# Kernel tuning notes

Measured on AMD Instinct MI355X. Metric: run time of the kernel, lower is better.

Reference implementation:

```python
"""Hybrid decoder trunk: 4 layers of an interleaved + parallel hybrid with Hymba-style meta tokens.

Even layers: RG-LRU (Griffin) and chunked gated linear attention (GLA) run as parallel head
groups behind one combined input projection and one output projection. Odd layers: multi-head
latent attention (DeepSeek-V3 MLA) with a decoupled rotary key. Every branch is gated
Mamba-block style by a SiLU path of its own width. Pre-RMSNorm, plain residual adds, final RMSNorm.

Inputs : x (BATCH, SEQ, D_MODEL) float32, positions (BATCH, SEQ) int32, learned parameters.
Output : (BATCH, SEQ, D_MODEL); the 16 prepended meta tokens are dropped.
"""
import jax, jax.numpy as jnp
from jax import lax
import numpy as np

D_MODEL = 1024
BATCH = 8
SEQ = 2048
DEPTH = 4

N_META = 16
EPS = 1e-6
RNN_WIDTH = D_MODEL
RNN_BLOCKS = 8
RNN_BLOCK = RNN_WIDTH // RNN_BLOCKS
CONV_WIDTH = 4
RGLRU_C = 8.0
GLA_HEADS = 4
GLA_DK = D_MODEL // 2 // GLA_HEADS
GLA_DV = D_MODEL // GLA_HEADS
GLA_GATE_RANK = 16
GLA_TAU = 16.0
GLA_CHUNK = 64
MLA_HEADS = 16
MLA_NOPE = 64
MLA_ROPE = 32
MLA_V = 64
MLA_Q_RANK = D_MODEL // 2
MLA_KV_RANK = D_MODEL // 4
ROPE_BASE = 10000.0
Q_BLOCK = 128

N_AB = (DEPTH + 1) // 2
N_C = DEPTH // 2

EVEN_SPLITS = (RNN_WIDTH, RNN_WIDTH, GLA_HEADS * GLA_DK, GLA_HEADS * GLA_DK,
               GLA_HEADS * GLA_DV, GLA_GATE_RANK, GLA_HEADS * GLA_DV)
EVEN_IN = sum(EVEN_SPLITS)
EVEN_MIX = RNN_WIDTH + GLA_HEADS * GLA_DV
ODD_SPLITS = (MLA_Q_RANK, MLA_KV_RANK, MLA_ROPE, MLA_HEADS * MLA_V)
ODD_IN = sum(ODD_SPLITS)
ODD_MIX = MLA_HEADS * MLA_V


def _split(t, sizes):
    idx = np.cumsum(sizes)[:-1].tolist()
    return jnp.split(t, idx, axis=-1)


def rmsnorm(x, g):
    xf = x.astype(jnp.float32)
    y = xf * lax.rsqrt(jnp.mean(xf * xf, axis=-1, keepdims=True) + EPS)
    return (y * g.astype(jnp.float32)).astype(x.dtype)


def apply_rope(x, cos, sin):
    xf = x.astype(jnp.float32)
    x1, x2 = jnp.split(xf, 2, axis=-1)
    return jnp.concatenate([x1 * cos - x2 * sin, x2 * cos + x1 * sin], axis=-1).astype(x.dtype)


def causal_conv(x, w, b):
    T = x.shape[1]
    xp = jnp.pad(x, ((0, 0), (CONV_WIDTH - 1, 0), (0, 0)))
    y = xp[:, 0:T] * w[0]
    for k in range(1, CONV_WIDTH):
        y = y + xp[:, k:k + T] * w[k]
    return y + b


def rglru(x, gate_a_w, gate_a_b, gate_x_w, gate_x_b, lam):
    B, T, _ = x.shape
    xf = x.astype(jnp.float32)
    xb = xf.reshape(B, T, RNN_BLOCKS, RNN_BLOCK)
    r = jax.nn.sigmoid(jnp.einsum('btgi,gij->btgj', xb, gate_a_w.astype(jnp.float32)).reshape(B, T, RNN_WIDTH)
                       + gate_a_b.astype(jnp.float32))
    i = jax.nn.sigmoid(jnp.einsum('btgi,gij->btgj', xb, gate_x_w.astype(jnp.float32)).reshape(B, T, RNN_WIDTH)
                       + gate_x_b.astype(jnp.float32))
    log_a = -RGLRU_C * r * jax.nn.softplus(-lam.astype(jnp.float32))
    a = jnp.exp(log_a)
    u = jnp.sqrt(-jnp.expm1(2.0 * log_a)) * (i * xf)

    def combine(e1, e2):
        a1, b1 = e1
        a2, b2 = e2
        return a1 * a2, a2 * b1 + b2

    _, h = lax.associative_scan(combine, (a, u), axis=1)
    return h.astype(x.dtype)


def gla_chunked(q, k, v, log_alpha):
    B, T, H, DK = q.shape
    DV = v.shape[-1]
    dtype = v.dtype
    pad = (-N_META) % GLA_CHUNK
    padf = lambda t: jnp.pad(t.astype(jnp.float32), ((0, 0), (pad, 0), (0, 0), (0, 0)))
    q, k, v, la = padf(q), padf(k), padf(v), padf(log_alpha)
    Tp = T + pad
    N = Tp // GLA_CHUNK

    def chunks(t):
        return t.reshape(B, N, GLA_CHUNK, H, t.shape[-1]).transpose(1, 0, 3, 2, 4)

    q, k, v, la = chunks(q), chunks(k), chunks(v), chunks(la)
    b = jnp.cumsum(la, axis=3)
    b_last = b[:, :, :, -1:, :]
    q_dec = q * jnp.exp(b)
    k_inv = k * jnp.exp(-b)
    k_end = k * jnp.exp(b_last - b)
    causal = jnp.tril(jnp.ones((GLA_CHUNK, GLA_CHUNK), dtype=bool))
    s = jnp.where(causal, jnp.einsum('nbhcd,nbhsd->nbhcs', q_dec, k_inv), 0.0)
    o_intra = jnp.einsum('nbhcs,nbhse->nbhce', s, v)

    def step(S, inp):
        qd, ke, vv, bl = inp
        o = jnp.einsum('bhcd,bhde->bhce', qd, S)
        S = jnp.exp(bl)[:, :, 0, :, None] * S + jnp.einsum('bhcd,bhce->bhde', ke, vv)
        return S, o

    S0 = jnp.zeros((B, H, DK, DV), jnp.float32)
    _, o_inter = lax.scan(step, S0, (q_dec, k_end, v, b_last))
    o = (o_intra + o_inter).transpose(1, 0, 3, 2, 4).reshape(B, Tp, H, DV)[:, pad:]
    return o.astype(dtype)


def ab_mixer(h, w_in, conv_w, conv_b, gate_a_w, gate_a_b, gate_x_w, gate_x_b, lam,
             alpha_w, alpha_b, gla_norm, w_out):
    B, T, _ = h.shape
    xa, ga, q, k, v, ad, gb = _split(h @ w_in, EVEN_SPLITS)
    ya = rglru(causal_conv(xa, conv_w, conv_b), gate_a_w, gate_a_b, gate_x_w, gate_x_b, lam)
    ya = ya * jax.nn.silu(ga)
    q = q.reshape(B, T, GLA_HEADS, GLA_DK) * (GLA_DK ** -0.5)
    k = k.reshape(B, T, GLA_HEADS, GLA_DK)
    v = v.reshape(B, T, GLA_HEADS, GLA_DV)
    log_alpha = jax.nn.log_sigmoid((ad @ alpha_w + alpha_b).astype(jnp.float32)) / GLA_TAU
    log_alpha = log_alpha.reshape(B, T, GLA_HEADS, GLA_DK)
    ob = rmsnorm(gla_chunked(q, k, v, log_alpha), gla_norm).reshape(B, T, GLA_HEADS * GLA_DV)
    ob = ob * jax.nn.silu(gb)
    return jnp.concatenate([ya, ob], axis=-1) @ w_out


def causal_mla_attention(q_nope, q_rope, k_nope, k_rope, v):
    T = q_nope.shape[1]
    Tp = -(-T // Q_BLOCK) * Q_BLOCK
    padt = lambda t: jnp.pad(t, ((0, 0), (0, Tp - T)) + ((0, 0),) * (t.ndim - 2))
    q_nope, q_rope, k_nope, k_rope, v = map(padt, (q_nope, q_rope, k_nope, k_rope, v))
    scale = (MLA_NOPE + MLA_ROPE) ** -0.5
    outs = []
    for n in range(Tp // Q_BLOCK):
        q0, q1 = n * Q_BLOCK, (n + 1) * Q_BLOCK
        s = (jnp.einsum('bqhd,bkhd->bhqk', q_nope[:, q0:q1], k_nope[:, :q1])
             + jnp.einsum('bqhr,bkr->bhqk', q_rope[:, q0:q1], k_rope[:, :q1]))
        s = s.astype(jnp.float32) * scale
        qi = jnp.arange(q0, q1)[:, None]
        ki = jnp.arange(q1)[None, :]
        s = jnp.where(ki <= qi, s, -jnp.inf)
        p = jax.nn.softmax(s, axis=-1).astype(v.dtype)
        outs.append(jnp.einsum('bhqk,bkhd->bqhd', p, v[:, :q1]))
    return jnp.concatenate(outs, axis=1)[:, :T]


def mla_mixer(h, w_in, q_norm, w_q_up, kv_norm, w_kv_up, w_out, cos, sin):
    B, T, _ = h.shape
    cq, ckv, k_rope, gate = _split(h @ w_in, ODD_SPLITS)
    q = (rmsnorm(cq, q_norm) @ w_q_up).reshape(B, T, MLA_HEADS, MLA_NOPE + MLA_ROPE)
    q_nope, q_rope = q[..., :MLA_NOPE], q[..., MLA_NOPE:]
    kv = (rmsnorm(ckv, kv_norm) @ w_kv_up).reshape(B, T, MLA_HEADS, MLA_NOPE + MLA_V)
    k_nope, v = kv[..., :MLA_NOPE], kv[..., MLA_NOPE:]
    q_rope = apply_rope(q_rope, cos[:, :, None, :], sin[:, :, None, :])
    k_rope = apply_rope(k_rope, cos, sin)
    o = causal_mla_attention(q_nope, q_rope, k_nope, k_rope, v).reshape(B, T, ODD_MIX)
    return (o * jax.nn.silu(gate)) @ w_out


def setup_inputs(seed: int = 0) -> dict:
    key = jax.random.key(seed)
    ks = iter(jax.random.split(key, 32))
    nrm = lambda shape, scale: jax.random.normal(next(ks), shape, jnp.float32) * scale
    u = jax.random.uniform(next(ks), (N_AB, RNN_WIDTH), jnp.float32, 0.9, 0.999)
    s = u ** (1.0 / RGLRU_C)
    lam = jnp.log(s) - jnp.log1p(-s)
    return {
        "x": nrm((BATCH, SEQ, D_MODEL), 1.0),
        "positions": jnp.broadcast_to(jnp.arange(SEQ, dtype=jnp.int32)[None], (BATCH, SEQ)),
        "meta_tokens": nrm((N_META, D_MODEL), 1.0),
        "ab_norm": 1.0 + nrm((N_AB, D_MODEL), 0.1),
        "ab_w_in": nrm((N_AB, D_MODEL, EVEN_IN), D_MODEL ** -0.5),
        "ab_conv_w": nrm((N_AB, CONV_WIDTH, RNN_WIDTH), CONV_WIDTH ** -0.5),
        "ab_conv_b": nrm((N_AB, RNN_WIDTH), 0.01),
        "ab_gate_a_w": nrm((N_AB, RNN_BLOCKS, RNN_BLOCK, RNN_BLOCK), RNN_BLOCK ** -0.5),
        "ab_gate_a_b": nrm((N_AB, RNN_WIDTH), 0.01),
        "ab_gate_x_w": nrm((N_AB, RNN_BLOCKS, RNN_BLOCK, RNN_BLOCK), RNN_BLOCK ** -0.5),
        "ab_gate_x_b": nrm((N_AB, RNN_WIDTH), 0.01),
        "ab_lru_lambda": lam,
        "ab_alpha_w": nrm((N_AB, GLA_GATE_RANK, GLA_HEADS * GLA_DK), GLA_GATE_RANK ** -0.5),
        "ab_alpha_b": nrm((N_AB, GLA_HEADS * GLA_DK), 0.1),
        "ab_gla_norm": 1.0 + nrm((N_AB, GLA_DV), 0.1),
        "ab_w_out": nrm((N_AB, EVEN_MIX, D_MODEL), EVEN_MIX ** -0.5),
        "c_norm": 1.0 + nrm((N_C, D_MODEL), 0.1),
        "c_w_in": nrm((N_C, D_MODEL, ODD_IN), D_MODEL ** -0.5),
        "c_q_norm": 1.0 + nrm((N_C, MLA_Q_RANK), 0.1),
        "c_w_q_up": nrm((N_C, MLA_Q_RANK, MLA_HEADS * (MLA_NOPE + MLA_ROPE)), MLA_Q_RANK ** -0.5),
        "c_kv_norm": 1.0 + nrm((N_C, MLA_KV_RANK), 0.1),
        "c_w_kv_up": nrm((N_C, MLA_KV_RANK, MLA_HEADS * (MLA_NOPE + MLA_V)), MLA_KV_RANK ** -0.5),
        "c_w_out": nrm((N_C, ODD_MIX, D_MODEL), ODD_MIX ** -0.5),
        "final_norm": 1.0 + nrm((D_MODEL,), 0.1),
    }


def reference(x, positions, meta_tokens, ab_norm, ab_w_in, ab_conv_w, ab_conv_b, ab_gate_a_w,
              ab_gate_a_b, ab_gate_x_w, ab_gate_x_b, ab_lru_lambda, ab_alpha_w, ab_alpha_b,
              ab_gla_norm, ab_w_out, c_norm, c_w_in, c_q_norm, c_w_q_up, c_kv_norm, c_w_kv_up,
              c_w_out, final_norm):
    B = x.shape[0]
    meta = jnp.broadcast_to(meta_tokens.astype(x.dtype)[None], (B, N_META, D_MODEL))
    h = jnp.concatenate([meta, x], axis=1)
    meta_pos = jnp.broadcast_to(jnp.arange(N_META, dtype=positions.dtype)[None], (B, N_META))
    pos = jnp.concatenate([meta_pos, positions + N_META], axis=1)
    inv_freq = ROPE_BASE ** (-jnp.arange(0, MLA_ROPE, 2, dtype=jnp.float32) / MLA_ROPE)
    ang = pos.astype(jnp.float32)[..., None] * inv_freq
    cos, sin = jnp.cos(ang), jnp.sin(ang)
    for layer in range(DEPTH):
        j = layer // 2
        if layer % 2 == 0:
            h = h + ab_mixer(rmsnorm(h, ab_norm[j]), ab_w_in[j], ab_conv_w[j], ab_conv_b[j],
                             ab_gate_a_w[j], ab_gate_a_b[j], ab_gate_x_w[j], ab_gate_x_b[j],
                             ab_lru_lambda[j], ab_alpha_w[j], ab_alpha_b[j], ab_gla_norm[j],
                             ab_w_out[j])
        else:
            h = h + mla_mixer(rmsnorm(h, c_norm[j]), c_w_in[j], c_q_norm[j], c_w_q_up[j],
                              c_kv_norm[j], c_w_kv_up[j], c_w_out[j], cos, sin)
    h = rmsnorm(h, final_norm)
    return h[:, N_META:]
```

## Files before the change

### kernel.hip

```cpp
#include <hip/hip_runtime.h>
#include <hip/hip_cooperative_groups.h>
#include <cstdio>
#include <cmath>
namespace cg = cooperative_groups;

typedef unsigned short bf16_t;
typedef short bf16x8 __attribute__((ext_vector_type(8)));
typedef float f32x4 __attribute__((ext_vector_type(4)));
typedef unsigned u32x4 __attribute__((ext_vector_type(4)));
typedef unsigned u32x2 __attribute__((ext_vector_type(2)));

constexpr int T_ = 2064;
constexpr int M_ = 8 * T_;
constexpr int TP_ = 2112;
constexpr float EPS_ = 1e-6f;
constexpr int SMEM_BYTES = 75776;
constexpr float QSCALE_MLA = 0.10206207261596575f * 1.4426950408889634f;

constexpr size_t W_PER_J = 11796480;
constexpr size_t W_IN_E = 0, W_OUT_E = 5373952, W_IN_O = 7471104, W_Q = 9437184, W_KV = 10223616, W_O = 10747904;

struct Params {
  const float* x; const int* positions; const float* meta;
  const float *ab_norm, *ab_w_in, *ab_conv_w, *ab_conv_b, *ab_gate_a_w, *ab_gate_a_b, *ab_gate_x_w, *ab_gate_x_b,
// ... 331 lines not shown
    } else {
#pragma unroll
      for (int ti = 0; ti < TI; ++ti) {
        const int tok = tokr(ti);
        const int b = tok / T_, t = tok - b * T_;
        bf16_t* vb = ws.VT + ((size_t)(b * 16 + hd) * 64) * TP_ + t;
#pragma unroll
        for (int ni = 0; ni < 4; ++ni) {
          const f32x4 v = scale4(acc[ni][ti], rs[ti]);
#pragma unroll
          for (int jj = 0; jj < 4; ++jj) if (okr(ti)) vb[(size_t)(ni * 16 + 4 * lq + jj) * TP_] = f2bf(v[jj]);
        }
      }
    }
  } else {
#pragma unroll
    for (int ni = 0; ni < 4; ++ni)
#pragma unroll
      for (int ti = 0; ti < TI; ++ti) {
        if (!okr(ti)) continue;
        const size_t off = (size_t)tokr(ti) * 1024 + nw + ni * 16 + 4 * lq;
        const u32x2 hi = *(const u32x2*)(ws.HHI + off), lo = *(const u32x2*)(ws.HLO + off);
        const float h0 = bflo(hi.x) + bflo(lo.x) + acc[ni][ti][0], h1 = bfhi(hi.x) + bfhi(lo.x) + acc[ni][ti][1];
        const float h2 = bflo(hi.y) + bflo(lo.y) + acc[ni][ti][2], h3 = bfhi(hi.y) + bfhi(lo.y) + acc[ni][ti][3];
        u32x2 nh; nh.x = cvt_pk_bf16(h0, h1); nh.y = cvt_pk_bf16(h2, h3);
        u32x2 nl; nl.x = cvt_pk_bf16(h0 - bflo(nh.x), h1 - bfhi(nh.x)); nl.y = cvt_pk_bf16(h2 - bflo(nh.y), h3 - bfhi(nh.y));
        if (!dry) { *(u32x2*)(ws.HHI + off) = nh; *(u32x2*)(ws.HLO + off) = nl; }
      }
  }
}

__device__ __forceinline__ float sumsq8(bf16x8 v) {
  const u32x4 u = __builtin_bit_cast(u32x4, v);
  float s = 0.f, t;
  t = bflo(u.x); s += t * t; t = bfhi(u.x); s += t * t; t = bflo(u.y); s += t * t; t = bfhi(u.y); s += t * t;
  t = bflo(u.z); s += t * t; t = bfhi(u.z); s += t * t; t = bflo(u.w); s += t * t; t = bfhi(u.w); s += t * t;
  return s;
}
__device__ __forceinline__ void tile_of(int pos, int ntn, int& mt, int& nt) {
  const int full = 64 * ntn;
  if (pos < full) { const int panel = pos / (8 * ntn); const int rem = pos - panel * 8 * ntn; nt = rem >> 3; mt = panel * 8 + (rem & 7); }
  else { mt = 64; nt = pos - full; }
}
template <int EPI>
__device__ __forceinline__ void gemm_wide(const WS& ws, const bf16_t* A, int lda, const bf16_t* __restrict__ W, int K, float invK,
                                          int ntn, int ntiles, int bid) {
  unsigned char* As = smem_all + half_id() * 32768;
  unsigned char* Bs = smem_all + 65536;
  float* rsl = (float*)(smem_all + 131072 + half_id() * 1024);
  const int tid = opaque_tid(), lane = tid & 63, w = tid >> 6, wm = w >> 1, wn = w & 1, lr = lane & 15, lq = lane >> 4;
  const int tid5 = opaque_tid512(), hh = half_id();
  const int G = gridDim.x;
  const int nk = K >> 6;
  if (bid < ntiles) {
    const int my_tiles = (ntiles - 1 - bid) / G + 1;
    const int last_id = bid + (my_tiles - 1) * G;
    const int S = my_tiles * nk;
    f32x4 accA[4][4], accB[4][4];
#pragma unroll
    for (int a = 0; a < 4; ++a)
#pragma unroll
      for (int b = 0; b < 4; ++b) { accA[a][b] = (f32x4){0.f, 0.f, 0.f, 0.f}; accB[a][b] = (f32x4){0.f, 0.f, 0.f, 0.f}; }
    u32x4 ra[4], rb[4];
    float ss[4] = {0.f, 0.f, 0.f, 0.f};
    int l_id = bid, l_kt = 0, c_id = bid, c_kt = 0, st_kt = 0;
    const int srow = tid >> 3;
    const int soff = srow * 128 + (((tid & 7) ^ (srow & 7)) << 4);
    const int wrow = tid5 >> 3;
    const int woff = wrow * 128 + (((tid5 & 7) ^ (wrow & 7)) << 4);
    auto issue = [&]() {
      const int idc = l_id < last_id ? l_id : last_id;
      int mt, nt; tile_of(idc, ntn, mt, nt);
      const int arow = mt * 256 + hh * 128 + srow;
      const bf16_t* akb = A + l_kt * 64 + (tid & 7) * 8;
      const bf16_t* wp = W + (size_t)(nt * 256 + wrow) * K + l_kt * 64 + (tid5 & 7) * 8;
#pragma unroll
      for (int i = 0; i < 4; ++i) {
        int r = arow + 32 * i; r = r < M_ ? r : M_ - 1;
        ra[i] = *(const u32x4*)(akb + (size_t)r * lda);
        rb[i] = *(const u32x4*)(wp + (size_t)i * 64 * K);
      }
      if (++l_kt == nk) { l_kt = 0; l_id += G; }
    };
    auto store = [&](int buf) {
#pragma unroll
      for (int i = 0; i < 4; ++i) {
        ss[i] += sumsq8(__builtin_bit_cast(bf16x8, ra[i]));
        *(u32x4*)(As + buf * 16384 + i * 4096 + soff) = ra[i];
        *(u32x4*)(Bs + buf * 32768 + i * 8192 + woff) = rb[i];
      }
      if (++st_kt == nk) {
        st_kt = 0;
#pragma unroll
        for (int i = 0; i < 4; ++i) {
          float t = ss[i];
          t += __shfl_xor(t, 1); t += __shfl_xor(t, 2); t += __shfl_xor(t, 4);
          if ((tid & 7) == 0) rsl[srow + 32 * i] = rsqrtf(t * invK + EPS_);
          ss[i] = 0.f;
        }
      }
    };
    auto compute = [&](int buf) {
      const unsigned char* Ab = As + buf * 16384 + (wn * 64 + lr) * 128;
      const unsigned char* Bb = Bs + buf * 32768 + (wm * 64 + lr) * 128;
#pragma unroll
      for (int ks = 0; ks < 2; ++ks) {
        const int sw = ((ks * 4 + lq) ^ (lr & 7)) << 4;
        bf16x8 xf[4], wf[4];
#pragma unroll
        for (int i = 0; i < 4; ++i) { xf[i] = *(const bf16x8*)(Ab + i * 2048 + sw); wf[i] = *(const bf16x8*)(Bb + i * 2048 + sw); }
#pragma unroll
        for (int ni = 0; ni < 4; ++ni)
#pragma unroll
          for (int ti = 0; ti < 4; ++ti) accA[ni][ti] = MFMA16(wf[ni], xf[ti], accA[ni][ti]);
#pragma unroll
        for (int i = 0; i < 4; ++i) wf[i] = *(const bf16x8*)(Bb + 16384 + i * 2048 + sw);
#pragma unroll
        for (int ni = 0; ni < 4; ++ni)
#pragma unroll
          for (int ti = 0; ti < 4; ++ti) accB[ni][ti] = MFMA16(wf[ni], xf[ti], accB[ni][ti]);
      }
    };
    auto tile_end = [&]() {
      float rs[4];
#pragma unroll
      for (int ti = 0; ti < 4; ++ti) rs[ti] = rsl[wn * 64 + ti * 16 + lr];
      int mt, nt; tile_of(c_id, ntn, mt, nt);
      const int tokb = mt * 256 + hh * 128;
      if (tokb < M_) {
        gemm_epilogue<EPI, 4>(ws, accA, rs, tokb, nt * 256, wm, wn, lr, lq, false);
        if (nt * 256 + 128 < 5248) gemm_epilogue<EPI, 4>(ws, accB, rs, tokb, nt * 256 + 128, wm, wn, lr, lq, false);
      }
#pragma unroll
      for (int a = 0; a < 4; ++a)
#pragma unroll
        for (int b = 0; b < 4; ++b) { accA[a][b] = (f32x4){0.f, 0.f, 0.f, 0.f}; accB[a][b] = (f32x4){0.f, 0.f, 0.f, 0.f}; }
      c_id += G;
    };
    issue();
    store(0);
    __syncthreads();
#pragma unroll 1
    for (int s = 0; s < S; ++s) {
      issue();
      compute(s & 1);
      if (++c_kt == nk) { c_kt = 0; tile_end(); }
      store((s + 1) & 1);
      __syncthreads();
    }
  }
  __syncthreads();
}

__device__ __forceinline__ void rem_tile(int pos, int& mt, int& nt) { if (pos < 65) { mt = pos; nt = 40; } else { mt = 64; nt = pos - 65; } }
template <bool RS, int EPI, int TI, int TMAP = 0>
__device__ __forceinline__ void gemm_stream(const WS& ws, const bf16_t* A0, const bf16_t* A1, int lda, int ktsplit, int kstride,
                                            const bf16_t* __restrict__ W, int K, float invK, int ntn, int ntiles, int bid, bool dry) {
  constexpr int BMH = (TI == 5) ? 129 : 128;
  constexpr int ASTG = 16384;
  unsigned char* As = smem;
  unsigned char* Bs = smem_all + 2 * ASTG;
  float* rsl = (float*)(smem + 65536);
  int xbase = 66048;
  asm volatile("" : "+v"(xbase));
  unsigned char* Ax0 = smem + xbase;
  const int tid = opaque_tid(), lane = tid & 63, w = tid >> 6, wm = w >> 1, wn = w & 1, lr = lane & 15, lq = lane >> 4;
  const int tid5 = opaque_tid512(), hh = half_id();
  const int G = gridDim.x;
  const int nk = K >> 6;
  if (bid < ntiles) {
    const int my_tiles = (ntiles - 1 - bid) / G + 1;
    const int last_id = bid + (my_tiles - 1) * G;
    const int S = my_tiles * nk;
    f32x4 acc[4][TI];
#pragma unroll
    for (int a = 0; a < 4; ++a)
#pragma unroll
      for (int b = 0; b < TI; ++b) acc[a][b] = (f32x4){0.f, 0.f, 0.f, 0.f};
    u32x4 ra0[4], rb0[2], ra1[4], rb1[2];
    u32x4 rx0 = (u32x4){0u, 0u, 0u, 0u}, rx1 = (u32x4){0u, 0u, 0u, 0u};
    float ss[5] = {0.f, 0.f, 0.f, 0.f, 0.f};
    int l_id = bid, l_kt = 0, c_id = bid, c_kt = 0, st_kt = 0;
    const int srow = tid >> 3;
    const int soff = srow * 128 + (((tid & 7) ^ (srow & 7)) << 4);

    const int wrow = tid5 >> 3;
    const int woff = wrow * 128 + (((tid5 & 7) ^ (wrow & 7)) << 4);
    auto issue = [&](u32x4 (&ra)[4], u32x4 (&rb)[2], u32x4& rx) {
      const int idc = l_id < last_id ? l_id : last_id;
      int mt, nt; if (TMAP == 1) rem_tile(idc, mt, nt); else tile_of(idc, ntn, mt, nt);
      const bf16_t* A = (l_kt < ktsplit) ? A0 : A1;
      const int kk = (l_kt < ktsplit) ? l_kt : l_kt - ktsplit;
      const int arow = mt * 2 * BMH + hh * BMH + srow;
      const bf16_t* akb = A + kk * kstride + (tid & 7) * 8;
      const bf16_t* wp = W + (size_t)(nt * 128 + wrow) * K + l_kt * 64 + (tid5 & 7) * 8;
#pragma unroll
      for (int i = 0; i < 4; ++i) {
        int r = arow + 32 * i; r = r < M_ ? r : M_ - 1;
        ra[i] = *(const u32x4*)(akb + (size_t)r * lda);
      }
#pragma unroll
      for (int i = 0; i < 2; ++i) rb[i] = *(const u32x4*)(wp + (size_t)i * 64 * K);
      if (TI == 5) { if (srow == 0) rx = *(const u32x4*)(akb + (size_t)(arow + 128) * lda); }
      if (++l_kt == nk) { l_kt = 0; l_id += G; }
    };
    auto store = [&](const u32x4 (&ra)[4], const u32x4 (&rb)[2], const u32x4& rx, int buf) {
#pragma unroll
      for (int i = 0; i < 4; ++i) {
        if (RS) ss[i] += sumsq8(__builtin_bit_cast(bf16x8, ra[i]));
        *(u32x4*)(As + buf * ASTG + i * 4096 + soff) = ra[i];
      }
#pragma unroll
      for (int i = 0; i < 2; ++i) *(u32x4*)(Bs + buf * 16384 + i * 8192 + woff) = rb[i];
      if (TI == 5) {
        if (RS) ss[4] += sumsq8(__builtin_bit_cast(bf16x8, rx));
        if (srow == 0) *(u32x4*)(Ax0 + buf * 128 + ((tid & 7) << 4)) = rx;
      }
      if (RS) {
        if (++st_kt == nk) {
          st_kt = 0;
#pragma unroll
          for (int i = 0; i < TI; ++i) {
            float t = ss[i];
            t += __shfl_xor(t, 1); t += __shfl_xor(t, 2); t += __shfl_xor(t, 4);
            if ((tid & 7) == 0 && i < 4) rsl[srow + 32 * i] = rsqrtf(t * invK + EPS_);
            ss[i] = 0.f;
          }
        }
      }
    };
    auto compute = [&](int buf) {
      const unsigned char* Ab = As + buf * ASTG + (wn * 64 + lr) * 128;
      const unsigned char* Ax = Ax0 + buf * 128;
      const unsigned char* Bb = Bs + buf * 16384 + (wm * 64 + lr) * 128;
#pragma unroll
      for (int ks = 0; ks < 2; ++ks) {
        if (TI == 5 && ks == 1) __builtin_amdgcn_sched_barrier(0);
        const int sw = ((ks * 4 + lq) ^ (lr & 7)) << 4;
        bf16x8 wf[4], xf[TI];
#pragma unroll
        for (int i = 0; i < 4; ++i) {
          wf[i] = *(const bf16x8*)(Bb + i * 2048 + sw);
          xf[i] = *(const bf16x8*)(Ab + i * 2048 + sw);
        }
        if (TI == 5) xf[TI - 1] = *(const bf16x8*)(Ax + ((ks * 4 + lq) << 4));
#pragma unroll
        for (int ni = 0; ni < 4; ++ni)
#pragma unroll
          for (int ti = 0; ti < TI; ++ti) acc[ni][ti] = MFMA16(wf[ni], xf[ti], acc[ni][ti]);
      }
    };
    auto tile_end = [&]() {
      float rs[TI];
#pragma unroll
      for (int ti = 0; ti < TI; ++ti) rs[ti] = 1.f;
      if (RS) {
#pragma unroll
        for (int ti = 0; ti < TI; ++ti) rs[ti] = rsl[(ti < 4 ? wn * 64 + ti * 16 : 0) + lr];
      }
      int mt, nt; if (TMAP == 1) rem_tile(c_id, mt, nt); else tile_of(c_id, ntn, mt, nt);
      const int tokb = mt * 2 * BMH + hh * BMH;
      if (tokb < M_) gemm_epilogue<EPI, TI>(ws, acc, rs, tokb, nt * 128, wm, wn, lr, lq, dry);
#pragma unroll
      for (int a = 0; a < 4; ++a)
#pragma unroll
        for (int b = 0; b < TI; ++b) acc[a][b] = (f32x4){0.f, 0.f, 0.f, 0.f};
      c_id += G;
    };

    issue(ra0, rb0, rx0);
    issue(ra1, rb1, rx1);
    store(ra0, rb0, rx0, 0);
    __syncthreads();
#pragma unroll 1
    for (int s = 0; s < S; s += 2) {
      issue(ra0, rb0, rx0);
      compute(0);
      store(ra1, rb1, rx1, 1);
      __syncthreads();
      issue(ra1, rb1, rx1);
      compute(1);
      c_kt += 2;
      if (c_kt == nk) { c_kt = 0; tile_end(); }
      store(ra0, rb0, rx0, 0);
      __syncthreads();
    }
  }
  __syncthreads();
}

__device__ __forceinline__ void gla_decay_unit(const Params& p, const WS& ws, int j, int u) {
  const int c = u % 33; const int bh = u / 33; const int hd = bh & 3, b = bh >> 2;
  bf16_t* Qs = (bf16_t*)smem;
  bf16_t* Ks = Qs + 64 * 136;
  float* ADs = (float*)(smem + 2 * 64 * 136 * 2);
  float* HT = ADs + 64 * 16;
  const int tid = opaque_tid();
  const int tbase = 64 * c - 48;
#pragma unroll
  for (int i = 0; i < 4; ++i) {
    const int ci = tid + 256 * i; const int row = ci >> 4, ch = ci & 15; const int t = tbase + row;
    u32x4 qv = (u32x4){0, 0, 0, 0}, kv = (u32x4){0, 0, 0, 0};
    if (t >= 0) {
      qv = *(const u32x4*)(ws.Q + (size_t)(b * T_ + t) * 512 + hd * 128 + ch * 8);
      kv = *(const u32x4*)(ws.K + (size_t)(b * T_ + t) * 512 + hd * 128 + ch * 8);
    }
// ... 495 lines not shown
    for (int i = 0; i < 2; ++i) {
      const int ci = tid + 256 * i; const int dv = ci >> 3, ch = ci & 7;
      *(u32x4*)(Vl + buf * 64 * 72 + dv * 72 + ch * 8) = vreg[i];
    }
  };
  const int nkt2 = (nkt + 1) & ~1;
  loadg(0, kregA, vregA);
  loadg(1, kregB, vregB);
  stores(0, kregA, vregA);
  __syncthreads();
  auto body = [&](int kt, int buf, u32x4 (&kreg)[3], u32x4 (&vreg)[2], const u32x4 (&kregn)[3], const u32x4 (&vregn)[2]) {
    { const int kn = kt + 2 < nkt2 ? kt + 2 : nkt2 - 1; loadg(kn, kreg, vreg); }
    const bf16_t* Kb = Kt + buf * 64 * 104;
    const bf16_t* Vb = Vl + buf * 64 * 72;
    f32x4 s[4][2];
#pragma unroll
    for (int mt = 0; mt < 4; ++mt) {
      s[mt][0] = (f32x4){0.f, 0.f, 0.f, 0.f}; s[mt][1] = (f32x4){0.f, 0.f, 0.f, 0.f};
#pragma unroll
      for (int ks = 0; ks < 3; ++ks) {
        const bf16x8 kf = *(const bf16x8*)(Kb + (16 * mt + lr) * 104 + 32 * ks + 8 * lq);
        s[mt][0] = MFMA16(kf, xq[0][ks], s[mt][0]);
        s[mt][1] = MFMA16(kf, xq[1][ks], s[mt][1]);
      }
    }
    if (kt >= 2 * qb) {
#pragma unroll
      for (int mt = 0; mt < 4; ++mt)
#pragma unroll
        for (int nt = 0; nt < 2; ++nt)
#pragma unroll
          for (int jj = 0; jj < 4; ++jj) {
            const int key = 64 * kt + 16 * mt + 4 * lq + jj;
            if (key > qi[nt]) s[mt][nt][jj] = -INFINITY;
          }
    }
    bf16x8 pf[2][2];
#pragma unroll
    for (int nt = 0; nt < 2; ++nt) {
      float mx = -INFINITY;
#pragma unroll
      for (int mt = 0; mt < 4; ++mt) mx = fmaxf(mx, fmaxf(fmaxf(s[mt][nt][0], s[mt][nt][1]), fmaxf(s[mt][nt][2], s[mt][nt][3])));
      mx = fmaxf(mx, __shfl_xor(mx, 16)); mx = fmaxf(mx, __shfl_xor(mx, 32));
      if (__builtin_amdgcn_ballot_w64(mx > mrun[nt]) != 0ull) {
        const float mnew = fmaxf(mrun[nt], mx);
        const float alpha = __builtin_amdgcn_exp2f(mrun[nt] - mnew);
        mrun[nt] = mnew;
        lsum[nt] *= alpha;
#pragma unroll
        for (int mt = 0; mt < 4; ++mt) oacc[mt][nt] = scale4(oacc[mt][nt], alpha);
      }
      const float mnew = mrun[nt];
      float ps = 0.f;
#pragma unroll
      for (int mt = 0; mt < 4; ++mt)
#pragma unroll
        for (int jj = 0; jj < 4; ++jj) { const float pv = __builtin_amdgcn_exp2f(s[mt][nt][jj] - mnew); s[mt][nt][jj] = pv; ps += pv; }
      lsum[nt] += ps;
#pragma unroll
      for (int ks = 0; ks < 2; ++ks) {
        u32x4 pk;
        pk.x = cvt_pk_bf16(s[2 * ks][nt][0], s[2 * ks][nt][1]); pk.y = cvt_pk_bf16(s[2 * ks][nt][2], s[2 * ks][nt][3]);
        pk.z = cvt_pk_bf16(s[2 * ks + 1][nt][0], s[2 * ks + 1][nt][1]); pk.w = cvt_pk_bf16(s[2 * ks + 1][nt][2], s[2 * ks + 1][nt][3]);
        pf[nt][ks] = as_bf16x8(pk);
      }
    }
#pragma unroll
    for (int mt = 0; mt < 4; ++mt)
#pragma unroll
      for (int ks = 0; ks < 2; ++ks) {
        const u32x2 lo = *(const u32x2*)(Vb + (16 * mt + lr) * 72 + 32 * ks + 4 * lq);
        const u32x2 hi = *(const u32x2*)(Vb + (16 * mt + lr) * 72 + 32 * ks + 16 + 4 * lq);
        const bf16x8 vf = as_bf16x8((u32x4){lo.x, lo.y, hi.x, hi.y});
        oacc[mt][0] = MFMA16(vf, pf[0][ks], oacc[mt][0]);
        oacc[mt][1] = MFMA16(vf, pf[1][ks], oacc[mt][1]);
      }
    stores(buf ^ 1, kregn, vregn);
    __syncthreads();
  };
#pragma unroll 1
  for (int kt = 0; kt < nkt2; kt += 2) {
    body(kt, 0, kregA, vregA, kregB, vregB);
    body(kt + 1, 1, kregB, vregB, kregA, vregA);
  }
#pragma unroll
  for (int nt = 0; nt < 2; ++nt) {
    float l = lsum[nt];
    l += __shfl_xor(l, 16); l += __shfl_xor(l, 32);
    const float inv = 1.f / l;
    if (qi[nt] < T_) {
      const size_t row = (size_t)(b * T_ + qi[nt]);
#pragma unroll
      for (int mt = 0; mt < 4; ++mt) {
        const u32x2 gv = *(const u32x2*)(ws.GATE + row * 1024 + hd * 64 + 16 * mt + 4 * lq);
        const float o0 = oacc[mt][nt][0] * inv * siluf_(bflo(gv.x)), o1 = oacc[mt][nt][1] * inv * siluf_(bfhi(gv.x));
        const float o2 = oacc[mt][nt][2] * inv * siluf_(bflo(gv.y)), o3 = oacc[mt][nt][3] * inv * siluf_(bfhi(gv.y));
        u32x2 pk; pk.x = cvt_pk_bf16(o0, o1); pk.y = cvt_pk_bf16(o2, o3);
        if (!dry) *(u32x2*)(ws.QB + row * 1536 + hd * 96 + 16 * mt + 4 * lq) = pk;
      }
    }
  }
}

__device__ __forceinline__ void phase_final(const Params& p, const WS& ws) {
  const int tidf = opaque_tid();
  const int lane = tidf & 63;
  const int gw = opaque_bid() * 4 + (tidf >> 6), nw = NVB * 4;
#pragma unroll 2
  for (int r = gw; r < 8 * 2048; r += nw) {
    const int b = r >> 11, s = r & 2047;
    const size_t hoff = (size_t)(b * T_ + 16 + s) * 1024;
    float4 v[4];
    float ssum = 0.f;
#pragma unroll
    for (int i = 0; i < 4; ++i) {
      const u32x2 hi = *(const u32x2*)(ws.HHI + hoff + i * 256 + lane * 4), lo = *(const u32x2*)(ws.HLO + hoff + i * 256 + lane * 4);
      v[i] = make_float4(bflo(hi.x) + bflo(lo.x), bfhi(hi.x) + bfhi(lo.x), bflo(hi.y) + bflo(lo.y), bfhi(hi.y) + bfhi(lo.y));
      ssum += v[i].x * v[i].x + v[i].y * v[i].y + v[i].z * v[i].z + v[i].w * v[i].w;
    }
#pragma unroll
    for (int o = 1; o < 64; o <<= 1) ssum += __shfl_xor(ssum, o);
    const float rstd = rsqrtf(ssum * (1.f / 1024.f) + EPS_);
#pragma unroll
    for (int i = 0; i < 4; ++i) {
      const float4 g = *(const float4*)(p.final_norm + i * 256 + lane * 4);
      float4 o; o.x = v[i].x * rstd * g.x; o.y = v[i].y * rstd * g.y; o.z = v[i].z * rstd * g.z; o.w = v[i].w * rstd * g.w;
      *(float4*)(p.out + (size_t)r * 1024 + i * 256 + lane * 4) = o;
    }
  }
}

__global__ void __launch_bounds__(512, 2) fwd_megakernel(Params p) {
  cg::grid_group grid = cg::this_grid();
  if (p.inv_freq[0] < 0.f) grid.sync();
  volatile LAS unsigned* xst = (volatile LAS unsigned*)(smem_all + 2 * SMEM_BYTES);
  if (threadIdx.x == 0) { xst[0] = 0u; xst[1] = 0u; xst[2] = 0u; xst[3] = 0u; }
  __syncthreads();
  const XcdBarrier xb = xcd_barrier_post((unsigned*)(p.ws + BAR_OFF), xst);
  {
    const WS ws = make_ws(p);
    phase_prologue(p, ws);
  }
  xcd_barrier(xb);
#pragma unroll 1
  for (int layer = 0; layer < 4; ++layer) {
    const int j = layer >> 1;
    if ((layer & 1) == 0) {
      {
        const WS ws = make_ws(p);
        const bf16_t* wb = ws.W + (size_t)j * W_PER_J;
#pragma unroll 1
        for (int rep = 0; rep < REP_GEMM; ++rep)
          { gemm_wide<EPI_E1>(ws, ws.HHI, 1024, wb + W_IN_E, 1024, 1.f / 1024.f, 20, 64 * 20, xcd_bid(opaque_rbid()));
            gemm_stream<true, EPI_E1, 4, 1>(ws, ws.HHI, nullptr, 1024, 1 << 30, 64, wb + W_IN_E, 1024, 1.f / 1024.f, 41, 105, opaque_rbid(), false); }
      }
      xcd_barrier(xb);
      {
        const WS ws = make_ws(p);
#pragma unroll 1
        for (int u = opaque_bid(); u < 8 * 4 * 33 + 64; u += NVB) {
          if (u < 64) conv_unit(p, ws, j, u); else gla_decay_unit(p, ws, j, u - 64);
        }
      }
      xcd_barrier(xb);
      {
#pragma unroll 1
        for (int rep = 0; rep < REP_E2; ++rep)
#pragma unroll 1
        for (int u = opaque_bid(); u < 512; u += NVB) {
          if (u & 1) { const WS ws = make_ws(p); rglru_unit(p, ws, j, u >> 1, rep < REP_E2 - 1); }
          else { const WS ws = make_ws(p); gla_unit(p, ws, u >> 1, rep < REP_E2 - 1); }
        }
      }
      xcd_barrier(xb);
      {
        const WS ws = make_ws(p);
        phase_gla_norm(p, ws, j);
      }
      xcd_barrier(xb);
      {
        const WS ws = make_ws(p);
        const bf16_t* wb = ws.W + (size_t)j * W_PER_J;
#pragma unroll 1
        for (int rep = 0; rep < REP_GEMM; ++rep)
          gemm_stream<false, EPI_RES, 5>(ws, ws.GA, ws.V, 1024, 16, 64, wb + W_OUT_E, 2048, 0.f, 8, 64 * 8, xcd_bid(opaque_rbid()), rep < REP_GEMM - 1);
      }
      xcd_barrier(xb);
    } else {
      {
        const WS ws = make_ws(p);
        const bf16_t* wb = ws.W + (size_t)j * W_PER_J;
#pragma unroll 1
        for (int rep = 0; rep < REP_GEMM; ++rep)
          gemm_stream<true, EPI_O1, 4>(ws, ws.HHI, nullptr, 1024, 1 << 30, 64, wb + W_IN_O, 1024, 1.f / 1024.f, 15, 65 * 15, xcd_bid(opaque_rbid()), false);
      }
      xcd_barrier(xb);
      {
        const WS ws = make_ws(p);
        const bf16_t* wb = ws.W + (size_t)j * W_PER_J;
#pragma unroll 1
        for (int rep = 0; rep < REP_GEMM; ++rep) {
          gemm_stream<true, EPI_Q, 4>(ws, ws.CQ, nullptr, 512, 1 << 30, 64, wb + W_Q, 512, 1.f / 512.f, 12, 65 * 12, xcd_bid(opaque_rbid()), false);
          gemm_stream<true, EPI_KV, 4>(ws, ws.CKV, nullptr, 256, 1 << 30, 64, wb + W_KV, 256, 1.f / 256.f, 16, 65 * 16, xcd_bid((opaque_rbid() + (int)(gridDim.x >> 1)) % (int)gridDim.x), false);
        }
      }
      xcd_barrier(xb);
      {
        const WS ws = make_ws(p);
#pragma unroll 1
        for (int rep = 0; rep < REP_ATTN; ++rep)
#pragma unroll 1
        for (int r = 0, b0 = opaque_bid(); r * NVB < 17 * 128; ++r) {
          const int u = r * NVB + ((r & 1) ? NVB - 1 - b0 : b0);
          if (u < 17 * 128) attn_unit(ws, u, rep < REP_ATTN - 1);
          __syncthreads();
        }
      }
      xcd_barrier(xb);
      {
        const WS ws = make_ws(p);
        const bf16_t* wb = ws.W + (size_t)j * W_PER_J;
#pragma unroll 1
        for (int rep = 0; rep < REP_GEMM; ++rep)
          gemm_stream<false, EPI_RES, 5>(ws, ws.QB, nullptr, 1536, 1 << 30, 96, wb + W_O, 1024, 0.f, 8, 64 * 8, xcd_bid(opaque_rbid()), rep < REP_GEMM - 1);
      }
      xcd_barrier(xb);
    }
  }
  {
    const WS ws = make_ws(p);
    phase_final(p, ws);
  }
}

extern "C" void kernel_launch(void* const* d_in, const int* in_sizes, int n_in, void* d_out, int out_size, void* d_ws,
                              size_t ws_size, hipStream_t stream) {
  static int grid_blocks = 0;
  if (!grid_blocks) {
    int dev = 0, cus = 0, per_cu = 0;
    hipGetDevice(&dev);
    hipDeviceGetAttribute(&cus, hipDeviceAttributeMultiprocessorCount, dev);
    hipOccupancyMaxActiveBlocksPerMultiprocessor(&per_cu, fwd_megakernel, 512, 0);
    per_cu = 1;
    grid_blocks = cus * per_cu;
  }
  Params p{};
  p.x = (const float*)d_in[0]; p.positions = (const int*)d_in[1]; p.meta = (const float*)d_in[2];
  p.ab_norm = (const float*)d_in[3]; p.ab_w_in = (const float*)d_in[4]; p.ab_conv_w = (const float*)d_in[5];
  p.ab_conv_b = (const float*)d_in[6]; p.ab_gate_a_w = (const float*)d_in[7]; p.ab_gate_a_b = (const float*)d_in[8];
  p.ab_gate_x_w = (const float*)d_in[9]; p.ab_gate_x_b = (const float*)d_in[10]; p.ab_lam = (const float*)d_in[11];
  p.ab_alpha_w = (const float*)d_in[12]; p.ab_alpha_b = (const float*)d_in[13]; p.ab_gla_norm = (const float*)d_in[14];
  p.ab_w_out = (const float*)d_in[15]; p.c_norm = (const float*)d_in[16]; p.c_w_in = (const float*)d_in[17];
  p.c_q_norm = (const float*)d_in[18]; p.c_w_q_up = (const float*)d_in[19]; p.c_kv_norm = (const float*)d_in[20];
  p.c_w_kv_up = (const float*)d_in[21]; p.c_w_out = (const float*)d_in[22]; p.final_norm = (const float*)d_in[23];
  p.out = (float*)d_out;
  p.ws = (unsigned char*)d_ws;
  for (int i = 0; i < 16; ++i) p.inv_freq[i] = (float)pow(10000.0, -(double)i / 16.0);
  hipMemsetAsync((unsigned char*)d_ws + BAR_OFF, 0, XCD_BAR_WORDS * 4, stream);
  void* args[] = {&p};
  hipError_t e = hipLaunchCooperativeKernel((void*)fwd_megakernel, dim3(grid_blocks), dim3(512), args, 0, stream);
  if (e != hipSuccess) fprintf(stderr, "cooperative launch failed: %s (grid %d)\n", hipGetErrorString(e), grid_blocks);
}
```

Before: 2.491 ms.

## Split-K the remainder tiles of the even-layer input GEMM across block halves

Replaces the streamed remainder-tile GEMM for the even-layer input projection with a dedicated routine. Each of the 169 remainder tiles (129 row tiles of the last N column plus 40 column tiles of the last row block) is computed by one block whose two halves each take half of K. The halves reduce their partial accumulators and RMS sums of squares through shared memory before a single epilogue. This aims to shorten the tail after the wide GEMM by using more blocks with less K work each, at the cost of a shared-memory reduction and extra LDS beyond SMEM_BYTES.

New measurement: 2.469 ms. About the same (-0.9%).

```diff
diff --git a/kernel.hip b/kernel.hip
--- a/kernel.hip
+++ b/kernel.hip
@@ -507,6 +507,100 @@
   __syncthreads();
 }
 
+__device__ __forceinline__ void gemm_rem_splitk(const WS& ws, const bf16_t* A, const bf16_t* __restrict__ W, int bid) {
+  unsigned char* As = smem;
+  unsigned char* Bs = smem + 32768;
+  float* xacc = (float*)(smem_all + SMEM_BYTES);
+  float* xss = (float*)(smem_all + SMEM_BYTES + 65536);
+  float* rsl = (float*)(smem_all + 65536);
+  const int tid = opaque_tid(), lane = tid & 63, w = tid >> 6, wm = w >> 1, wn = w & 1, lr = lane & 15, lq = lane >> 4;
+  const int hh = half_id();
+  if (bid < 169) {
+    int rt, nt;
+    if (bid < 129) { rt = bid; nt = 40; } else { rt = 128; nt = bid - 129; }
+    f32x4 acc[4][4];
+#pragma unroll
+    for (int a = 0; a < 4; ++a)
+#pragma unroll
+      for (int b = 0; b < 4; ++b) acc[a][b] = (f32x4){0.f, 0.f, 0.f, 0.f};
+    u32x4 ra[4], rb[4];
+    float ss[4] = {0.f, 0.f, 0.f, 0.f};
+    const int srow = tid >> 3;
+    const int soff = srow * 128 + (((tid & 7) ^ (srow & 7)) << 4);
+    const bf16_t* ap = A + (size_t)(rt * 128 + srow) * 1024 + hh * 512 + (tid & 7) * 8;
+    const bf16_t* wp = W + (size_t)(nt * 128 + srow) * 1024 + hh * 512 + (tid & 7) * 8;
+    auto issue = [&](int kt) {
+#pragma unroll
+      for (int i = 0; i < 4; ++i) {
+        ra[i] = *(const u32x4*)(ap + (size_t)i * 32 * 1024 + kt * 64);
+        rb[i] = *(const u32x4*)(wp + (size_t)i * 32 * 1024 + kt * 64);
+      }
+    };
+    auto store = [&](int buf) {
+#pragma unroll
+      for (int i = 0; i < 4; ++i) {
+        ss[i] += sumsq8(__builtin_bit_cast(bf16x8, ra[i]));
+        *(u32x4*)(As + buf * 16384 + i * 4096 + soff) = ra[i];
+        *(u32x4*)(Bs + buf * 16384 + i * 4096 + soff) = rb[i];
+      }
+    };
+    issue(0);
+    store(0);
+    __syncthreads();
+#pragma unroll 1
+    for (int kt = 0; kt < 8; ++kt) {
+      const int buf = kt & 1;
+      if (kt + 1 < 8) issue(kt + 1);
+      const unsigned char* Ab = As + buf * 16384 + (wn * 64 + lr) * 128;
+      const unsigned char* Bb = Bs + buf * 16384 + (wm * 64 + lr) * 128;
+#pragma unroll
+      for (int ks = 0; ks < 2; ++ks) {
+        const int sw = ((ks * 4 + lq) ^ (lr & 7)) << 4;
+        bf16x8 wf[4], xf[4];
+#pragma unroll
+        for (int i = 0; i < 4; ++i) { wf[i] = *(const bf16x8*)(Bb + i * 2048 + sw); xf[i] = *(const bf16x8*)(Ab + i * 2048 + sw); }
+#pragma unroll
+        for (int ni = 0; ni < 4; ++ni)
+#pragma unroll
+          for (int ti = 0; ti < 4; ++ti) acc[ni][ti] = MFMA16(wf[ni], xf[ti], acc[ni][ti]);
+      }
+      if (kt + 1 < 8) store(buf ^ 1);
+      __syncthreads();
+    }
+#pragma unroll
+    for (int i = 0; i < 4; ++i) {
+      float t = ss[i];
+      t += __shfl_xor(t, 1); t += __shfl_xor(t, 2); t += __shfl_xor(t, 4);
+      if ((tid & 7) == 0) { if (hh) xss[srow + 32 * i] = t; else rsl[srow + 32 * i] = t; }
+    }
+    if (hh) {
+#pragma unroll
+      for (int a = 0; a < 4; ++a)
+#pragma unroll
+        for (int b = 0; b < 4; ++b)
+#pragma unroll
+          for (int e = 0; e < 4; ++e) xacc[((a * 4 + b) * 4 + e) * 256 + tid] = acc[a][b][e];
+    }
+    __syncthreads();
+    if (!hh) {
+#pragma unroll
+      for (int a = 0; a < 4; ++a)
+#pragma unroll
+        for (int b = 0; b < 4; ++b)
+#pragma unroll
+          for (int e = 0; e < 4; ++e) acc[a][b][e] += xacc[((a * 4 + b) * 4 + e) * 256 + tid];
+      float rs[4];
+#pragma unroll
+      for (int ti = 0; ti < 4; ++ti) {
+        const int r = wn * 64 + ti * 16 + lr;
+        rs[ti] = rsqrtf((rsl[r] + xss[r]) * (1.f / 1024.f) + EPS_);
+      }
+      gemm_epilogue<EPI_E1, 4>(ws, acc, rs, rt * 128, nt * 128, wm, wn, lr, lq, false);
+    }
+  }
+  __syncthreads();
+}
+
 __device__ __forceinline__ void rem_tile(int pos, int& mt, int& nt) { if (pos < 65) { mt = pos; nt = 40; } else { mt = 64; nt = pos - 65; } }
 template <bool RS, int EPI, int TI, int TMAP = 0>
 __device__ __forceinline__ void gemm_stream(const WS& ws, const bf16_t* A0, const bf16_t* A1, int lda, int ktsplit, int kstride,
@@ -1308,7 +1402,7 @@
 #pragma unroll 1
         for (int rep = 0; rep < REP_GEMM; ++rep)
           { gemm_wide<EPI_E1>(ws, ws.HHI, 1024, wb + W_IN_E, 1024, 1.f / 1024.f, 20, 64 * 20, xcd_bid(opaque_rbid()));
-            gemm_stream<true, EPI_E1, 4, 1>(ws, ws.HHI, nullptr, 1024, 1 << 30, 64, wb + W_IN_E, 1024, 1.f / 1024.f, 41, 105, opaque_rbid(), false); }
+            gemm_rem_splitk(ws, ws.HHI, wb + W_IN_E, opaque_rbid()); }
       }
       xcd_barrier(xb);
       {
```
